# Kernel tuning notes

Measured on AMD Instinct MI355X. Metric: run time of the kernel, lower is better.

## Reference

```python
"""Bidirectional hybrid encoder trunk: DEPTH interleaved pre-norm residual layers.

Layer i uses token mixer (i mod 3): 0 = multi-scale centred pooling mixer (PoolFormer style),
1 = bidirectional chunked gated linear attention (GLA), 2 = grouped-query attention with
per-head q/k RMSNorm and 2-D axial rotary positions, swept in 128-query blocks.
Every branch is Mamba-style gated: a single combined input projection produces the mixer
streams plus a SiLU gate of the branch width that multiplies the mixer output before the
single output projection. Each sub-layer is adaLN-modulated (shift, scale, gate) by a
per-sequence conditioning vector c. A final RMSNorm closes the trunk.

Inputs:  x (BATCH, SEQ, D_MODEL) float32, c (BATCH, D_MODEL) float32, plus weights.
Output:  (BATCH, SEQ, D_MODEL).
"""
import jax, jax.numpy as jnp
from jax import lax

D_MODEL = 2048
BATCH = 4
SEQ = 8192
DEPTH = 4

N_MIXERS = 3
GRID_W = 64
BRANCH_W = D_MODEL
NORM_EPS = 1e-6

POOL_WINDOWS = (2, 4, 8, 16)
N_POOL_GROUPS = 4
POOL_GROUP_DIM = BRANCH_W // N_POOL_GROUPS

GLA_HEADS = 4
GLA_KEY_W = D_MODEL // 2
GLA_VAL_W = BRANCH_W
GLA_DK = GLA_KEY_W // GLA_HEADS
GLA_DV = GLA_VAL_W // GLA_HEADS
GLA_LOWRANK = 16
GLA_TAU = 16.0
GLA_CHUNK = 64

ATTN_HEAD_DIM = 128
ATTN_HEADS = BRANCH_W // ATTN_HEAD_DIM
ATTN_KV_HEADS = 4
ATTN_GROUP = ATTN_HEADS // ATTN_KV_HEADS
ATTN_Q_W = ATTN_HEADS * ATTN_HEAD_DIM
ATTN_KV_W = ATTN_KV_HEADS * ATTN_HEAD_DIM
ATTN_BLOCK = 128
ROPE_AXIS_DIM = ATTN_HEAD_DIM // 2
ROPE_THETA = 10000.0


def rms_norm(x, eps=NORM_EPS):
    xf = x.astype(jnp.float32)
    return (xf * lax.rsqrt(jnp.mean(xf * xf, axis=-1, keepdims=True) + eps)).astype(x.dtype)


def ada_modulation(c, w, b):
    m = jnp.dot(jax.nn.silu(c), w) + b
    shift, scale, gate = jnp.split(m, 3, axis=-1)
    return shift[:, None], scale[:, None], gate[:, None]


def centred_window_mean(u, w):
    """Mean of u over positions [t - w//2, t + w//2 - 1] clipped to the sequence (pad excluded)."""
    T = u.shape[1]
    csum = jnp.cumsum(u.astype(jnp.float32), axis=1)
    P = jnp.concatenate([jnp.zeros_like(csum[:, :1]), csum], axis=1)
    t = jnp.arange(T)
    lo = jnp.maximum(t - w // 2, 0)
    hi = jnp.minimum(t + w // 2, T)
    cnt = (hi - lo).astype(jnp.float32)
    return ((P[:, hi] - P[:, lo]) / cnt[None, :, None]).astype(u.dtype)


def pool_mixer(h, w_in, w_grp, scale, w_out):
    B, T, _ = h.shape
    u, g = jnp.split(h @ w_in, 2, axis=-1)
    ug = u.reshape(B, T, N_POOL_GROUPS, POOL_GROUP_DIM)
    pooled = jnp.stack(
        [centred_window_mean(ug[:, :, i], w) - ug[:, :, i] for i, w in enumerate(POOL_WINDOWS)],
        axis=2)
    y = jnp.einsum('btgc,gcd->btgd', pooled, w_grp).reshape(B, T, BRANCH_W) * scale
    return (y * jax.nn.silu(g)) @ w_out


def gla_chunked_scan(q, k, v, log_a, include_diag):
    """One-direction GLA: S_t = diag(a_t) S_{t-1} + k_t v_t^T, o_t = q_t S_t (inclusive) or
    q_t (S_t - k_t v_t^T) (strict). q,k,log_a: (B,T,H,DK); v: (B,T,H,DV) -> (B,T,H,DV) float32."""
    B, T, H, DK = q.shape
    DV = v.shape[-1]
    nc = T // GLA_CHUNK

    def to_chunks(z):
        return z.astype(jnp.float32).reshape(B, nc, GLA_CHUNK, H, z.shape[-1]).transpose(1, 0, 3, 2, 4)

    qc, kc, vc, ac = to_chunks(q), to_chunks(k), to_chunks(v), to_chunks(log_a)
    mask = jnp.tril(jnp.ones((GLA_CHUNK, GLA_CHUNK), dtype=bool), 0 if include_diag else -1)

    def step(S, inp):
        qi, ki, vi, ai = inp
        b = jnp.cumsum(ai, axis=2)
        o_inter = jnp.einsum('bhcd,bhde->bhce', qi * jnp.exp(b), S)
        diff = b[:, :, :, None, :] - b[:, :, None, :, :]
        decay = jnp.exp(jnp.where(mask[:, :, None], diff, -jnp.inf))
        A = jnp.sum(qi[:, :, :, None, :] * ki[:, :, None, :, :] * decay, axis=-1)
        o_intra = jnp.einsum('bhij,bhje->bhie', A, vi)
        b_last = b[:, :, -1:, :]
        S_new = jnp.exp(b_last[:, :, 0, :])[..., None] * S + jnp.einsum(
            'bhjd,bhje->bhde', ki * jnp.exp(b_last - b), vi)
        return S_new, o_inter + o_intra

    S0 = jnp.zeros((B, H, DK, DV), jnp.float32)
    _, o = lax.scan(step, S0, (qc, kc, vc, ac))
    return o.transpose(1, 0, 3, 2, 4).reshape(B, T, H, DV)


def gla_mixer(h, w_in, fwd_w1, fwd_w2, fwd_b, bwd_w1, bwd_w2, bwd_b, norm_g, w_out):
    B, T, _ = h.shape
    q, k, v, g = jnp.split(h @ w_in, [GLA_KEY_W, 2 * GLA_KEY_W, 2 * GLA_KEY_W + GLA_VAL_W], axis=-1)
    q = (q * GLA_DK ** -0.5).reshape(B, T, GLA_HEADS, GLA_DK)
    k = k.reshape(B, T, GLA_HEADS, GLA_DK)
    v = v.reshape(B, T, GLA_HEADS, GLA_DV)

    def log_decay(w1, w2, b):
        z = ((h @ w1) @ w2 + b).astype(jnp.float32)
        return (jax.nn.log_sigmoid(z) / GLA_TAU).reshape(B, T, GLA_HEADS, GLA_DK)

    rev = lambda z: z[:, ::-1]
    o_fwd = gla_chunked_scan(q, k, v, log_decay(fwd_w1, fwd_w2, fwd_b), include_diag=True)
    o_bwd = rev(gla_chunked_scan(rev(q), rev(k), rev(v), rev(log_decay(bwd_w1, bwd_w2, bwd_b)),
                                 include_diag=False))
    o = (rms_norm(o_fwd + o_bwd) * norm_g).reshape(B, T, GLA_VAL_W).astype(h.dtype)
    return (o * jax.nn.silu(g)) @ w_out


def axial_rope_tables(T):
    rows = T // GRID_W
    t = jnp.arange(T)
    row = (t // GRID_W - rows // 2).astype(jnp.float32)
    col = (t % GRID_W - GRID_W // 2).astype(jnp.float32)
    inv = ROPE_THETA ** (-jnp.arange(0, ROPE_AXIS_DIM, 2, dtype=jnp.float32) / ROPE_AXIS_DIM)
    ang = jnp.concatenate([row[:, None] * inv, col[:, None] * inv], axis=-1)
    return jnp.cos(ang), jnp.sin(ang)


def apply_rope(x, cos, sin):
    """Interleaved-pair rotation; x has the token axis at position 1."""
    shp = (cos.shape[0],) + (1,) * (x.ndim - 3) + (cos.shape[1],)
    cos = cos.reshape(shp).astype(x.dtype)
    sin = sin.reshape(shp).astype(x.dtype)
    xr = x.reshape(x.shape[:-1] + (-1, 2))
    x0, x1 = xr[..., 0], xr[..., 1]
    return jnp.stack([x0 * cos - x1 * sin, x0 * sin + x1 * cos], axis=-1).reshape(x.shape)


def attn_mixer(h, w_in, q_norm_g, k_norm_g, w_out):
    B, T, _ = h.shape
    q, k, v, g = jnp.split(h @ w_in, [ATTN_Q_W, ATTN_Q_W + ATTN_KV_W, ATTN_Q_W + 2 * ATTN_KV_W], axis=-1)
    q = rms_norm(q.reshape(B, T, ATTN_KV_HEADS, ATTN_GROUP, ATTN_HEAD_DIM)) * q_norm_g
    k = rms_norm(k.reshape(B, T, ATTN_KV_HEADS, ATTN_HEAD_DIM)) * k_norm_g
    v = v.reshape(B, T, ATTN_KV_HEADS, ATTN_HEAD_DIM)
    cos, sin = axial_rope_tables(T)
    q = apply_rope(q, cos, sin) * ATTN_HEAD_DIM ** -0.5
    k = apply_rope(k, cos, sin)
    nb = T // ATTN_BLOCK
    qb = q.reshape(B, nb, ATTN_BLOCK, ATTN_KV_HEADS, ATTN_GROUP, ATTN_HEAD_DIM).transpose(1, 0, 2, 3, 4, 5)

    def block(qi):
        s = jnp.einsum('bqkgd,bskd->bkgqs', qi, k, preferred_element_type=jnp.float32)
        p = jax.nn.softmax(s, axis=-1).astype(v.dtype)
        return jnp.einsum('bkgqs,bskd->bqkgd', p, v)

    o = lax.map(block, qb).transpose(1, 0, 2, 3, 4, 5).reshape(B, T, ATTN_Q_W)
    return (o * jax.nn.silu(g)) @ w_out


def setup_inputs(seed: int = 0) -> dict:
    key = jax.random.key(seed)
    ks = iter(jax.random.split(key, 40))
    n_pool = len(range(0, DEPTH, N_MIXERS))
    n_gla = len(range(1, DEPTH, N_MIXERS))
    n_attn = len(range(2, DEPTH, N_MIXERS))
    D = D_MODEL

    def nrm(shape, scale):
        return jax.random.normal(next(ks), shape, jnp.float32) * scale

    def gain(shape):
        return 1.0 + 0.1 * jax.random.normal(next(ks), shape, jnp.float32)

    return {
        "x": nrm((BATCH, SEQ, D), 1.0),
        "c": nrm((BATCH, D), 1.0),
        "w_mod": nrm((DEPTH, D, 3 * D), 0.5 * D ** -0.5),
        "b_mod": nrm((DEPTH, 3 * D), 0.02),
        "pool_w_in": nrm((n_pool, D, 2 * BRANCH_W), D ** -0.5),
        "pool_w_grp": nrm((n_pool, N_POOL_GROUPS, POOL_GROUP_DIM, POOL_GROUP_DIM), POOL_GROUP_DIM ** -0.5),
        "pool_scale": gain((n_pool, BRANCH_W)),
        "pool_w_out": nrm((n_pool, BRANCH_W, D), BRANCH_W ** -0.5),
        "gla_w_in": nrm((n_gla, D, 2 * GLA_KEY_W + 2 * GLA_VAL_W), D ** -0.5),
        "gla_fwd_w1": nrm((n_gla, D, GLA_LOWRANK), D ** -0.5),
        "gla_fwd_w2": nrm((n_gla, GLA_LOWRANK, GLA_KEY_W), GLA_LOWRANK ** -0.5),
        "gla_fwd_b": nrm((n_gla, GLA_KEY_W), 0.1),
        "gla_bwd_w1": nrm((n_gla, D, GLA_LOWRANK), D ** -0.5),
        "gla_bwd_w2": nrm((n_gla, GLA_LOWRANK, GLA_KEY_W), GLA_LOWRANK ** -0.5),
        "gla_bwd_b": nrm((n_gla, GLA_KEY_W), 0.1),
        "gla_norm_g": gain((n_gla, GLA_DV)),
        "gla_w_out": nrm((n_gla, GLA_VAL_W, D), GLA_VAL_W ** -0.5),
        "attn_w_in": nrm((n_attn, D, 2 * ATTN_Q_W + 2 * ATTN_KV_W), D ** -0.5),
        "attn_q_norm_g": gain((n_attn, ATTN_HEAD_DIM)),
        "attn_k_norm_g": gain((n_attn, ATTN_HEAD_DIM)),
        "attn_w_out": nrm((n_attn, ATTN_Q_W, D), ATTN_Q_W ** -0.5),
        "final_norm_g": gain((D,)),
    }


def reference(x, c, w_mod, b_mod, pool_w_in, pool_w_grp, pool_scale, pool_w_out,
              gla_w_in, gla_fwd_w1, gla_fwd_w2, gla_fwd_b, gla_bwd_w1, gla_bwd_w2, gla_bwd_b,
              gla_norm_g, gla_w_out, attn_w_in, attn_q_norm_g, attn_k_norm_g, attn_w_out,
              final_norm_g):
    for i in range(DEPTH):
        shift, scale, gate = ada_modulation(c, w_mod[i], b_mod[i])
        h = rms_norm(x) * (1.0 + scale) + shift
        kind, j = i % N_MIXERS, i // N_MIXERS
        if kind == 0:
            y = pool_mixer(h, pool_w_in[j], pool_w_grp[j], pool_scale[j], pool_w_out[j])
        elif kind == 1:
            y = gla_mixer(h, gla_w_in[j], gla_fwd_w1[j], gla_fwd_w2[j], gla_fwd_b[j],
                          gla_bwd_w1[j], gla_bwd_w2[j], gla_bwd_b[j], gla_norm_g[j], gla_w_out[j])
        else:
            y = attn_mixer(h, attn_w_in[j], attn_q_norm_g[j], attn_k_norm_g[j], attn_w_out[j])
        x = x + gate * y
    return rms_norm(x) * final_norm_g
```

## Files before the change

kernel.hip:

```cpp
#include <hip/hip_runtime.h>
#include <hip/hip_bf16.h>
#include <hip/hip_cooperative_groups.h>
#include <cstdio>
#include <cstdint>
#include <cmath>
namespace cg = cooperative_groups;

constexpr int NB = 4, SEQ = 8192, DM = 2048, MTOK = NB * SEQ;
constexpr float NEPS = 1e-6f;
constexpr size_t MiB = (size_t)1 << 20;
constexpr size_t WS_MOD = 0;
constexpr size_t WS_ROPE = 1 * MiB;
constexpr size_t WS_R = 5 * MiB;
constexpr size_t WS_DL = 9 * MiB;
constexpr size_t WS_W1T = 13 * MiB;
constexpr size_t WS_WB = 16 * MiB;
constexpr size_t WS_HB = 52 * MiB;
constexpr size_t WS_PROJ = 180 * MiB;
constexpr size_t WS_QKK = 564 * MiB;
constexpr size_t WS_END = 948 * MiB;

typedef unsigned short bf16_t;
typedef short bf16x8 __attribute__((ext_vector_type(8)));
typedef float f32x4 __attribute__((ext_vector_type(4)));
typedef unsigned u32x4 __attribute__((ext_vector_type(4)));
typedef unsigned u32x2 __attribute__((ext_vector_type(2)));
#define LAS __attribute__((address_space(3)))

typedef float f32x2 __attribute__((ext_vector_type(2)));
typedef __bf16 bf16x2_t __attribute__((ext_vector_type(2)));
__device__ __forceinline__ unsigned cvt_pk_bf16(float lo, float hi) { f32x2 v = {lo, hi}; bf16x2_t b = __builtin_convertvector(v, bf16x2_t); return __builtin_bit_cast(unsigned, b); }
__device__ __forceinline__ float bf_lo(unsigned w) { return __uint_as_float(w << 16); }
__device__ __forceinline__ float bf_hi(unsigned w) { return __uint_as_float(w & 0xffff0000u); }
__device__ __forceinline__ float bf2f(bf16_t b) { return __uint_as_float(((unsigned)b) << 16); }
__device__ __forceinline__ bf16_t f2bf(float f) { unsigned u = __float_as_uint(f); u += 0x7fffu + ((u >> 16) & 1u); return (bf16_t)(u >> 16); }
__device__ __forceinline__ float silu_f(float v) { return v * __builtin_amdgcn_rcpf(1.f + __builtin_amdgcn_exp2f(-1.4426950408889634f * v)); }
__device__ __forceinline__ float wave_sum(float v) {
#pragma unroll
    for (int o = 1; o < 64; o <<= 1) v += __shfl_xor(v, o);
    return v;
}
__device__ __forceinline__ int opaque_tid() { int t; asm volatile("v_mov_b32 %0, %1" : "=v"(t) : "v"((int)threadIdx.x)); return t; }

namespace pg8 {
#define PG8_LAS __attribute__((address_space(3)))
constexpr int BM = 256, BK = 64, HALF = 128, HTB = HALF * BK * 2  , STAGE_BYTES = 8 * HTB, NXCD = 8, WGM = 8;
__host__ __device__ __forceinline__ int lds_byte(int r, int c) { const int st = (r >> 4) * 2 + (c >> 5), rr = r & 15, cc = c & 31, ob = rr * 64 + cc * 2; return st * 1024 + (ob ^ (((ob >> 9) & 1) << 5)); }
__host__ __device__ __forceinline__ void stage_rc(int b, int& R, int& C) { const int st = b / 1024, sb = b % 1024, swz = sb ^ (((sb >> 9) & 1) << 5); R = (st >> 1) * 16 + swz / 64; C = (st & 1) * 32 + (swz % 64) / 2; }
__host__ __device__ __forceinline__ int perm32(int rho) { const int n = rho >> 4, i = rho & 15; return 8 * (i >> 2) + 4 * n + (i & 3); }
struct Unit { int pm, pn; };
struct Gemm { const bf16_t* A; const bf16_t* Bt; int M, N, K, lda, ldb, grp;
    __device__ __forceinline__ const char* aptr(const Unit& u) const { return (const char*)(A + (size_t)u.pm * BM * lda + (grp ? (size_t)(u.pn >> 1) * K : (size_t)0)); }
    __device__ __forceinline__ const char* bptr(const Unit& u) const { return (const char*)(Bt + (size_t)u.pn * BM * ldb); } };
struct StaticOrder {
    int nM, nN, nwg, G, c;
    __host__ __device__ void init(int M, int N, int G_, int c_) { nM = M / BM; nN = N / BM; nwg = nM * nN; G = G_; c = c_; }
    __host__ __device__ bool next(int i, Unit& u) const {
        const long L = (long)i * G + c; if (L >= nwg) return false;
        int wgid = (int)L; { const int q = nwg / NXCD, r = nwg % NXCD, xcd = wgid % NXCD, off = wgid / NXCD; wgid = (xcd < r ? xcd * (q + 1) : r * (q + 1) + (xcd - r) * q) + off; }
        const int nig = WGM * nN, gid = wgid / nig, fm = gid * WGM, gsz = (nM - fm) < WGM ? (nM - fm) : WGM;
        u.pm = fm + ((wgid % nig) % gsz); u.pn = (wgid % nig) / gsz; return true;
    }
    __device__ __forceinline__ void a_ready(const Unit&) const {}
    __device__ __forceinline__ void done(const Unit&) const {}
};
struct EpiStore {
    static constexpr bool PERM = true, AFTER_DRAIN = false;
    bf16_t* O; int ldc;
    __device__ __forceinline__ void operator()(const f32x4 (&acc)[2][2][4][2], const Unit& u, int wr, int wc, int fr, int fq) const {
        const int row0 = u.pm * BM + wr * 64 + fr, col0 = u.pn * BM + wc * 32 + 8 * fq;
#pragma unroll
        for (int ai = 0; ai < 2; ++ai)
#pragma unroll
            for (int m = 0; m < 4; ++m) { bf16_t* rowp = O + (size_t)(row0 + ai * HALF + m * 16) * ldc + col0;
#pragma unroll
                for (int bj = 0; bj < 2; ++bj) { const f32x4 v0 = acc[ai][bj][m][0], v1 = acc[ai][bj][m][1];
                    u32x4 w; w.x = cvt_pk_bf16(v0[0], v0[1]); w.y = cvt_pk_bf16(v0[2], v0[3]); w.z = cvt_pk_bf16(v1[0], v1[1]); w.w = cvt_pk_bf16(v1[2], v1[3]);
                    *(u32x4*)(rowp + bj * HALF) = w; } }
    }
};
struct EpiPool {
    static constexpr bool PERM = true, AFTER_DRAIN = false;
    bf16_t* O; const bf16_t* G; int ldg; const float* scale;
    __device__ __forceinline__ void operator()(const f32x4 (&acc)[2][2][4][2], const Unit& u, int wr, int wc, int fr, int fq) const {
        const int row0 = u.pm * BM + wr * 64 + fr, col0 = u.pn * BM + wc * 32 + 8 * fq;
        f32x4 sv[2][2];
#pragma unroll
        for (int bj = 0; bj < 2; ++bj)
#pragma unroll
            for (int n = 0; n < 2; ++n) sv[bj][n] = *(const f32x4*)(scale + col0 + bj * HALF + 4 * n);
#pragma unroll
        for (int ai = 0; ai < 2; ++ai)
#pragma unroll
            for (int m = 0; m < 4; ++m) { const size_t row = (size_t)(row0 + ai * HALF + m * 16);
#pragma unroll
                for (int bj = 0; bj < 2; ++bj) { const u32x4 gw = *(const u32x4*)(G + row * ldg + col0 + bj * HALF);
                    const f32x4 v0 = acc[ai][bj][m][0] * sv[bj][0], v1 = acc[ai][bj][m][1] * sv[bj][1];
                    u32x4 w;
                    w.x = cvt_pk_bf16(v0[0] * silu_f(bf_lo(gw.x)), v0[1] * silu_f(bf_hi(gw.x))); w.y = cvt_pk_bf16(v0[2] * silu_f(bf_lo(gw.y)), v0[3] * silu_f(bf_hi(gw.y)));
                    w.z = cvt_pk_bf16(v1[0] * silu_f(bf_lo(gw.z)), v1[1] * silu_f(bf_hi(gw.z))); w.w = cvt_pk_bf16(v1[2] * silu_f(bf_lo(gw.w)), v1[3] * silu_f(bf_hi(gw.w)));
                    *(u32x4*)(O + row * 2048 + col0 + bj * HALF) = w; } }
    }
};
struct EpiRes {
    static constexpr bool PERM = false, AFTER_DRAIN = false;
    const float* xi; float* xo; const float* gate;
    __device__ __forceinline__ void operator()(const f32x4 (&acc)[2][2][4][2], const Unit& u, int wr, int wc, int fr, int fq) const {
        const int row0 = u.pm * BM + wr * 64 + fr, col0 = u.pn * BM + wc * 32 + 4 * fq;
        const float* gp = gate + (size_t)((u.pm * BM) / SEQ) * 6144 + col0;
        f32x4 gv[2][2];
#pragma unroll
        for (int bj = 0; bj < 2; ++bj)
#pragma unroll
            for (int n = 0; n < 2; ++n) gv[bj][n] = *(const f32x4*)(gp + bj * HALF + n * 16);
#pragma unroll
        for (int ai = 0; ai < 2; ++ai)
#pragma unroll
            for (int m = 0; m < 4; ++m) { const size_t off = (size_t)(row0 + ai * HALF + m * 16) * 2048 + col0;
#pragma unroll
                for (int bj = 0; bj < 2; ++bj)
#pragma unroll
                    for (int n = 0; n < 2; ++n) { const f32x4 xv = *(const f32x4*)(xi + off + bj * HALF + n * 16);
                        *(f32x4*)(xo + off + bj * HALF + n * 16) = xv + gv[bj][n] * acc[ai][bj][m][n]; }
                asm volatile("" ::: "memory"); }
    }
};
template <class Epi, class Sched>
__device__ __forceinline__ void gemm_phase(PG8_LAS unsigned char* lds, const Gemm g, const Sched& S, const Epi& E) {
    const int tid = opaque_tid(), wid = __builtin_amdgcn_readfirstlane(tid >> 6), lane = tid & 63, wr = wid >> 2, wc = wid & 3, fr = lane & 15, fq = lane >> 4;
    const int K = g.K, nt = K / BK;
    unsigned voffA[2], voffB[2];
#pragma unroll
    for (int i = 0; i < 2; ++i) { int R, C; stage_rc(tid * 16 + i * 8192, R, C); const int Rb = Epi::PERM ? ((R & ~31) + perm32(R & 31)) : R;
        voffA[i] = (unsigned)(R * g.lda + C) * 2u; voffB[i] = (unsigned)(Rb * g.ldb + C) * 2u; }
    const size_t kstep = (size_t)(BK * 2);
    const size_t hstepA = (size_t)HALF * g.lda * 2, hstepB = (size_t)HALF * g.ldb * 2;
    const unsigned ldsw = (unsigned)wid * 1024u;
    const int aoff = lds_byte(wr * 64 + fr, fq * 8), boff = lds_byte(wc * 32 + fr, fq * 8);
#define PG8_SA(b, h) (((b) * 2 + (h)) * HTB)
#define PG8_SB(b, h) ((4 + (b) * 2 + (h)) * HTB)
#define PG8_STAGE(bufoff, gbase, voff) do { _Pragma("unroll") for (int _i = 0; _i < 2; ++_i) \
        __builtin_amdgcn_global_load_lds((const unsigned*)((const char*)(gbase) + (voff)[_i]), (PG8_LAS unsigned*)(lds + (bufoff) + ldsw + _i * 8192), 16, 0, 0); } while (0)
#define PG8_LDA(dst, b, h) do { _Pragma("unroll") for (int m = 0; m < 4; ++m) _Pragma("unroll") for (int k = 0; k < 2; ++k) dst[m][k] = *(const PG8_LAS bf16x8*)(lds + PG8_SA(b, h) + aoff + m * 2048 + k * 1024); } while (0)
#define PG8_LDB(dst, b, h) do { _Pragma("unroll") for (int n = 0; n < 2; ++n) _Pragma("unroll") for (int k = 0; k < 2; ++k) dst[n][k] = *(const PG8_LAS bf16x8*)(lds + PG8_SB(b, h) + boff + n * 2048 + k * 1024); } while (0)
#define PG8_MMA(ai, bj, At, Bt) do { __builtin_amdgcn_s_setprio(1); _Pragma("unroll") for (int m = 0; m < 4; ++m) _Pragma("unroll") for (int n = 0; n < 2; ++n) _Pragma("unroll") for (int k = 0; k < 2; ++k) \
        acc[ai][bj][m][n] = __builtin_amdgcn_mfma_f32_16x16x32_bf16(Bt[n][k], At[m][k], acc[ai][bj][m][n], 0, 0, 0); __builtin_amdgcn_s_setprio(0); } while (0)
#define PG8_WAIT_V(n) asm volatile("s_waitcnt vmcnt(" #n ")" ::: "memory")
#define PG8_WAIT_L(n) asm volatile("s_waitcnt lgkmcnt(" #n ")" ::: "memory")
#define PG8_BAR __builtin_amdgcn_s_barrier()
#define PG8_SCHED __builtin_amdgcn_sched_barrier(0)
    Unit cur, nxt; int ui = 0;
    if (!S.next(0, cur)) return;
    f32x4 acc[2][2][4][2];
#pragma unroll
    for (int a = 0; a < 2; ++a)
#pragma unroll
        for (int b = 0; b < 2; ++b)
#pragma unroll
            for (int m = 0; m < 4; ++m)
#pragma unroll
                for (int n = 0; n < 2; ++n) acc[a][b][m][n] = (f32x4){0.f, 0.f, 0.f, 0.f};
    bf16x8 At[4][2], B0[2][2], B1[2][2];
    const char* cA = g.aptr(cur); const char* cB = g.bptr(cur);
    S.a_ready(cur);
    PG8_STAGE(PG8_SB(0, 0), cB, voffB); PG8_STAGE(PG8_SA(0, 0), cA, voffA); PG8_STAGE(PG8_SB(0, 1), cB + hstepB, voffB); PG8_STAGE(PG8_SA(0, 1), cA + hstepA, voffA);
    if (wr == 1) PG8_BAR;
    PG8_WAIT_V(4); PG8_BAR;
    PG8_STAGE(PG8_SB(1, 0), cB + kstep, voffB); PG8_STAGE(PG8_SA(1, 0), cA + kstep, voffA); PG8_STAGE(PG8_SB(1, 1), cB + hstepB + kstep, voffB);
// ... 380 lines not shown
            acc0 = mfma16(*(const bf16x8*)(wp + ks * 32), av, acc0); acc1 = mfma16(*(const bf16x8*)(wp + 16 * 2048 + ks * 32), av, acc1); }
        float* rp = R + (size_t)(u * 16 + fr) * 32 + 4 * fq;
        *(f32x4*)rp = acc0; *(f32x4*)(rp + 16) = acc1;
    }
}
__device__ __forceinline__ void phase_gla_prep(const Args& a, LAS unsigned char* lds) {
    LAS float* rl = (LAS float*)lds;
    const int tid = opaque_tid(), dir = __builtin_amdgcn_readfirstlane(tid >> 8), d = tid & 255;
    const bf16_t* proj = (const bf16_t*)(a.ws + WS_PROJ); const float* R = (const float*)(a.ws + WS_R); float* DL = (float*)(a.ws + WS_DL);
    bf16_t* QT = (bf16_t*)(a.ws + WS_QKK) + (size_t)dir * MTOK * 1024; bf16_t* KT = (bf16_t*)(a.ws + WS_QKK + 128 * MiB) + (size_t)dir * MTOK * 1024;
    bf16_t* KH = (bf16_t*)(a.ws + WS_QKK + 256 * MiB);
    const float* w2 = dir ? a.gla_bwd_w2 : a.gla_fwd_w2; const float* bs = dir ? a.gla_bwd_b : a.gla_fwd_b;
    for (int u = blockIdx.x; u < 2048; u += gridDim.x) {
        const int b = u >> 9, cc = (u >> 2) & 127, h = u & 3, col = h * 256 + d; const size_t tok0 = (size_t)b * SEQ + cc * 64;
        *(LAS f32x4*)(rl + tid * 4) = *(const f32x4*)(R + tok0 * 32 + tid * 4);
        float w2c[16];
#pragma unroll
        for (int c = 0; c < 16; ++c) w2c[c] = w2[c * 1024 + col];
        const float bias = bs[col];
        __syncthreads();
        float bb[64]; float run = 0.f;
#pragma unroll
        for (int i = 0; i < 64; ++i) { const int t = dir ? 63 - i : i; float z = bias;
#pragma unroll
            for (int c4 = 0; c4 < 4; ++c4) { const f32x4 rv = *(const LAS f32x4*)(rl + t * 32 + dir * 16 + c4 * 4);
                z += rv.x * w2c[c4 * 4] + rv.y * w2c[c4 * 4 + 1] + rv.z * w2c[c4 * 4 + 2] + rv.w * w2c[c4 * 4 + 3]; }
            const float ls = fminf(z, 0.f) - __logf(1.f + __expf(-fabsf(z)));
            run += ls * 0.0625f; bb[i] = run; }
        const float blast = run;
        bf16_t* khp = KH + ((((size_t)dir * 4 + b) * 128 + cc) * 4 + h) * (256 * 64) + (size_t)d * 64;
#pragma unroll
        for (int gi = 0; gi < 8; ++gi) {
            float kh[8];
#pragma unroll
            for (int q = 0; q < 8; ++q) { const int i = gi * 8 + q, t = dir ? 63 - i : i;
                const float qv = bf2f(proj[(tok0 + t) * 6144 + col]), kv = bf2f(proj[(tok0 + t) * 6144 + 1024 + col]);
                QT[(tok0 + t) * 1024 + col] = f2bf(qv * 0.0625f * __expf(bb[i])); KT[(tok0 + t) * 1024 + col] = f2bf(kv * __expf(-bb[i]));
                kh[q] = kv * __expf(blast - bb[i]); }
            u32x4 o;
            if (dir) { o.x = cvt_pk_bf16(kh[7], kh[6]); o.y = cvt_pk_bf16(kh[5], kh[4]); o.z = cvt_pk_bf16(kh[3], kh[2]); o.w = cvt_pk_bf16(kh[1], kh[0]); }
            else     { o.x = cvt_pk_bf16(kh[0], kh[1]); o.y = cvt_pk_bf16(kh[2], kh[3]); o.z = cvt_pk_bf16(kh[4], kh[5]); o.w = cvt_pk_bf16(kh[6], kh[7]); }
            *(u32x4*)(khp + (dir ? 56 - gi * 8 : gi * 8)) = o;
        }
        DL[(((size_t)dir * 4 + b) * 128 + cc) * 1024 + col] = __expf(blast);
        __syncthreads();
    }
}
constexpr int SC_PQ = 528, SC_PS = 144;
constexpr int SC_QT = 0, SC_KT = SC_QT + 64 * SC_PQ, SC_KH = SC_KT + 64 * SC_PQ, SC_VT = SC_KH + 256 * SC_PS, SC_ST = SC_VT + 64 * SC_PS, SC_AM = SC_ST + 64 * SC_PQ, SC_DL = SC_AM + 64 * SC_PS, SC_END = SC_DL + 1024;
__device__ __forceinline__ bf16x8 frag(const LAS unsigned char* base, int pitch, int row, int ks, int fq) { return *(const LAS bf16x8*)(base + row * pitch + ks * 64 + fq * 16); }
__device__ __forceinline__ void phase_gla_scan(const Args& a, LAS unsigned char* lds) {
    const int tid = opaque_tid(), wave = __builtin_amdgcn_readfirstlane(tid >> 6), lane = tid & 63, fr = lane & 15, fq = lane >> 4;
    const bf16_t* proj = (const bf16_t*)(a.ws + WS_PROJ); const float* DLg = (const float*)(a.ws + WS_DL);
    for (int item = blockIdx.x; item < 256; item += gridDim.x) {
        const int xcd = item & 7, jj = item >> 3, bhd = xcd * 4 + (jj >> 3), es = jj & 7, b = bhd >> 3, h = (bhd >> 1) & 3, dir = bhd & 1;
        const bf16_t* QT = (const bf16_t*)(a.ws + WS_QKK) + (size_t)dir * MTOK * 1024 + h * 256;
        const bf16_t* KT = (const bf16_t*)(a.ws + WS_QKK + 128 * MiB) + (size_t)dir * MTOK * 1024 + h * 256;
        const bf16_t* KH = (const bf16_t*)(a.ws + WS_QKK + 256 * MiB);
        const bf16_t* V = proj + 2048 + h * 512 + es * 64;
        bf16_t* O = dir ? ((bf16_t*)(a.ws + WS_PROJ) + h * 512 + es * 64) : ((bf16_t*)(a.ws + WS_HB) + h * 512 + es * 64); const int ldo = dir ? 6144 : 2048;
        for (int i = tid; i < 64 * SC_PQ / 16; i += 512) *(LAS u32x4*)(lds + SC_ST + i * 16) = (u32x4){0u, 0u, 0u, 0u};
        f32x4 S[2][4];
#pragma unroll
        for (int i = 0; i < 2; ++i)
#pragma unroll
            for (int j = 0; j < 4; ++j) S[i][j] = (f32x4){0.f, 0.f, 0.f, 0.f};
        u32x4 rq[4], rk[4], rkh[4], rv; f32x4 rdl = (f32x4){0.f, 0.f, 0.f, 0.f};
#define SC_LOAD(c) do { const int cc_ = dir ? 127 - (c) : (c); const size_t tok0_ = (size_t)b * SEQ + cc_ * 64; \
        _Pragma("unroll") for (int i_ = 0; i_ < 4; ++i_) { const int idx_ = tid + 512 * i_; rq[i_] = *(const u32x4*)(QT + (tok0_ + (idx_ >> 5)) * 1024 + (idx_ & 31) * 8); rk[i_] = *(const u32x4*)(KT + (tok0_ + (idx_ >> 5)) * 1024 + (idx_ & 31) * 8); } \
        const bf16_t* khc_ = KH + ((((size_t)dir * 4 + b) * 128 + cc_) * 4 + h) * (256 * 64); \
        _Pragma("unroll") for (int i_ = 0; i_ < 4; ++i_) rkh[i_] = *(const u32x4*)(khc_ + (size_t)(tid + 512 * i_) * 8); \
        rv = *(const u32x4*)(V + (tok0_ + (tid >> 3)) * 6144 + (tid & 7) * 8); \
        if (tid < 64) rdl = *(const f32x4*)(DLg + (((size_t)dir * 4 + b) * 128 + cc_) * 1024 + h * 256 + tid * 4); } while (0)
        SC_LOAD(0);
        for (int c = 0; c < 128; ++c) {
            const int cc = dir ? 127 - c : c; const size_t tok0 = (size_t)b * SEQ + cc * 64;
#pragma unroll
            for (int i = 0; i < 4; ++i) { const int idx = tid + 512 * i; *(LAS u32x4*)(lds + SC_QT + (idx >> 5) * SC_PQ + (idx & 31) * 16) = rq[i]; *(LAS u32x4*)(lds + SC_KT + (idx >> 5) * SC_PQ + (idx & 31) * 16) = rk[i];
                *(LAS u32x4*)(lds + SC_KH + (idx >> 3) * SC_PS + (idx & 7) * 16) = rkh[i]; }
            { LAS bf16_t* vt = (LAS bf16_t*)(lds + SC_VT) + ((tid & 7) * 8) * (SC_PS / 2) + (tid >> 3);
              vt[0 * (SC_PS / 2)] = (bf16_t)(rv.x & 0xffffu); vt[1 * (SC_PS / 2)] = (bf16_t)(rv.x >> 16); vt[2 * (SC_PS / 2)] = (bf16_t)(rv.y & 0xffffu); vt[3 * (SC_PS / 2)] = (bf16_t)(rv.y >> 16);
              vt[4 * (SC_PS / 2)] = (bf16_t)(rv.z & 0xffffu); vt[5 * (SC_PS / 2)] = (bf16_t)(rv.z >> 16); vt[6 * (SC_PS / 2)] = (bf16_t)(rv.w & 0xffffu); vt[7 * (SC_PS / 2)] = (bf16_t)(rv.w >> 16); }
            if (tid < 64) *(LAS f32x4*)(lds + SC_DL + tid * 16) = rdl;
            __syncthreads();
            if (c + 1 < 128) SC_LOAD(c + 1);
            const int it = wave >> 1, et0 = (wave & 1) * 2;
            f32x4 oacc[2], am[2];
#pragma unroll
            for (int n = 0; n < 2; ++n) { oacc[n] = (f32x4){0.f, 0.f, 0.f, 0.f}; am[n] = (f32x4){0.f, 0.f, 0.f, 0.f}; }
#pragma unroll
            for (int ks = 0; ks < 8; ++ks) { const bf16x8 fqt = frag(lds + SC_QT, SC_PQ, it * 16 + fr, ks, fq);
#pragma unroll
                for (int n = 0; n < 2; ++n) { oacc[n] = mfma16(frag(lds + SC_ST, SC_PQ, (et0 + n) * 16 + fr, ks, fq), fqt, oacc[n]);
                                              am[n] = mfma16(frag(lds + SC_KT, SC_PQ, (et0 + n) * 16 + fr, ks, fq), fqt, am[n]); } }
#pragma unroll
            for (int n = 0; n < 2; ++n) { const int i = it * 16 + fr, j0 = (et0 + n) * 16 + 4 * fq; float v[4];
#pragma unroll
                for (int r = 0; r < 4; ++r) { const int j = j0 + r; const bool keep = dir ? (j > i) : (j <= i); v[r] = keep ? am[n][r] : 0.f; }
                u32x2 w; w.x = cvt_pk_bf16(v[0], v[1]); w.y = cvt_pk_bf16(v[2], v[3]); *(LAS u32x2*)(lds + SC_AM + i * SC_PS + j0 * 2) = w; }
            __syncthreads();
#pragma unroll
            for (int ks = 0; ks < 2; ++ks) { const bf16x8 fa = frag(lds + SC_AM, SC_PS, it * 16 + fr, ks, fq);
#pragma unroll
                for (int n = 0; n < 2; ++n) oacc[n] = mfma16(frag(lds + SC_VT, SC_PS, (et0 + n) * 16 + fr, ks, fq), fa, oacc[n]); }
#pragma unroll
            for (int n = 0; n < 2; ++n) { u32x2 w; w.x = cvt_pk_bf16(oacc[n][0], oacc[n][1]); w.y = cvt_pk_bf16(oacc[n][2], oacc[n][3]);
                *(u32x2*)(O + (tok0 + it * 16 + fr) * ldo + (et0 + n) * 16 + 4 * fq) = w; }
#pragma unroll
            for (int i = 0; i < 2; ++i) { const f32x4 dl4 = *(const LAS f32x4*)(lds + SC_DL + ((wave * 2 + i) * 16 + 4 * fq) * 4);
#pragma unroll
                for (int j = 0; j < 4; ++j) S[i][j] *= dl4; }
#pragma unroll
            for (int ks = 0; ks < 2; ++ks) {
                bf16x8 fv[4];
#pragma unroll
                for (int j = 0; j < 4; ++j) fv[j] = frag(lds + SC_VT, SC_PS, j * 16 + fr, ks, fq);
#pragma unroll
                for (int i = 0; i < 2; ++i) { const bf16x8 fk = frag(lds + SC_KH, SC_PS, (wave * 2 + i) * 16 + fr, ks, fq);
#pragma unroll
                    for (int j = 0; j < 4; ++j) S[i][j] = mfma16(fk, fv[j], S[i][j]); } }
            __syncthreads();
#pragma unroll
            for (int i = 0; i < 2; ++i)
#pragma unroll
                for (int j = 0; j < 4; ++j) { u32x2 w; w.x = cvt_pk_bf16(S[i][j][0], S[i][j][1]); w.y = cvt_pk_bf16(S[i][j][2], S[i][j][3]);
                    *(LAS u32x2*)(lds + SC_ST + (j * 16 + fr) * SC_PQ + ((wave * 2 + i) * 16 + 4 * fq) * 2) = w; }
        }
        __syncthreads();
#undef SC_LOAD
    }
}
__device__ __forceinline__ void phase_gla_post(bf16_t* hb, const bf16_t* proj, const float* ng) {
    const int tid_ = opaque_tid(), lane = tid_ & 63, wave = __builtin_amdgcn_readfirstlane(tid_ >> 6), gw = blockIdx.x * 8 + wave, NGW = gridDim.x * 8; (void)wave; (void)gw; (void)NGW; (void)lane;
    float g8[8];
#pragma unroll
    for (int q = 0; q < 8; ++q) g8[q] = ng[lane * 8 + q];
    for (int m = gw; m < MTOK; m += NGW) {
#pragma unroll
        for (int hh = 0; hh < 4; ++hh) { const int c = hh * 512 + lane * 8;
            const u32x4 wf = *(const u32x4*)(hb + (size_t)m * 2048 + c), wb = *(const u32x4*)(proj + (size_t)m * 6144 + c), wg = *(const u32x4*)(proj + (size_t)m * 6144 + 4096 + c);
            float o[8] = {bf_lo(wf.x) + bf_lo(wb.x), bf_hi(wf.x) + bf_hi(wb.x), bf_lo(wf.y) + bf_lo(wb.y), bf_hi(wf.y) + bf_hi(wb.y), bf_lo(wf.z) + bf_lo(wb.z), bf_hi(wf.z) + bf_hi(wb.z), bf_lo(wf.w) + bf_lo(wb.w), bf_hi(wf.w) + bf_hi(wb.w)};
            const float g[8] = {bf_lo(wg.x), bf_hi(wg.x), bf_lo(wg.y), bf_hi(wg.y), bf_lo(wg.z), bf_hi(wg.z), bf_lo(wg.w), bf_hi(wg.w)};
            float s = 0.f;
#pragma unroll
            for (int q = 0; q < 8; ++q) s += o[q] * o[q];
            const float rstd = __builtin_amdgcn_rsqf(wave_sum(s) * (1.f / 512.f) + NEPS);
#pragma unroll
            for (int q = 0; q < 8; ++q) o[q] = o[q] * rstd * g8[q] * silu_f(g[q]);
            u32x4 w; w.x = cvt_pk_bf16(o[0], o[1]); w.y = cvt_pk_bf16(o[2], o[3]); w.z = cvt_pk_bf16(o[4], o[5]); w.w = cvt_pk_bf16(o[6], o[7]);
            *(u32x4*)(hb + (size_t)m * 2048 + c) = w; }
    }
}

constexpr int LDS_BYTES = 160 * 1024;
static_assert(SC_END <= LDS_BYTES && (int)attn::SHM_ATTN <= LDS_BYTES && pg8::STAGE_BYTES <= LDS_BYTES, "LDS map");

#define GRID_SYNC() do { asm volatile("s_waitcnt vmcnt(0) lgkmcnt(0)" ::: "memory"); grid.sync(); __builtin_amdgcn_fence(__ATOMIC_ACQUIRE, "agent"); asm volatile("s_waitcnt vmcnt(0)" ::: "memory"); } while (0)
__global__ void __launch_bounds__(512, 2) fwd_megakernel(Args a) {
    extern __shared__ __attribute__((aligned(16))) unsigned char lds_raw[];
    LAS unsigned char* lds = (LAS unsigned char*)lds_raw;
    cg::grid_group grid = cg::this_grid();
    const int G = gridDim.x;
    float* mod = (float*)(a.ws + WS_MOD); float* rc = (float*)(a.ws + WS_ROPE); float* rs = rc + SEQ * 64;
    bf16_t* WB = (bf16_t*)(a.ws + WS_WB); bf16_t* WBG = (bf16_t*)(a.ws + WS_WB + 16 * MiB); bf16_t* WBO = (bf16_t*)(a.ws + WS_WB + 24 * MiB);
    bf16_t* HB = (bf16_t*)(a.ws + WS_HB); bf16_t* PROJ = (bf16_t*)(a.ws + WS_PROJ); bf16_t* YB = (bf16_t*)(a.ws + WS_QKK);

    phase_mod(a, lds, mod);
    __syncthreads();
    phase_rope_table(rc, rs);
    phase_weights(a, 0, lds);
    GRID_SYNC();

#ifndef NLAYERS
#define NLAYERS 4
#endif
    for (int L = 0; L < NLAYERS; ++L) {
        const int kind = L % 3, j = L / 3;
        const float* xin = (L == 0) ? a.x : a.out;
        const float* modL = mod + (size_t)L * 4 * 6144;
        if (L > 0) phase_weights(a, L, lds);
        phase_norm_mod(xin, modL, HB);
        GRID_SYNC();
        if (kind == 0) {
            { pg8::Gemm g{HB, WB, MTOK, 4096, 2048, 2048, 2048, 0}; pg8::StaticOrder S; S.init(MTOK, 4096, G, (int)blockIdx.x);
              pg8::EpiStore E{PROJ, 4096}; pg8::gemm_phase<pg8::EpiStore, pg8::StaticOrder>(lds, g, S, E); }
            GRID_SYNC();
            phase_pool(PROJ, HB);
            GRID_SYNC();
            { pg8::Gemm g{HB, WBG, MTOK, 2048, 512, 2048, 512, 1}; pg8::StaticOrder S; S.init(MTOK, 2048, G, (int)blockIdx.x);
              pg8::EpiPool E{YB, PROJ + 2048, 4096, a.pool_scale + (size_t)j * 2048}; pg8::gemm_phase<pg8::EpiPool, pg8::StaticOrder>(lds, g, S, E); }
            GRID_SYNC();
            { pg8::Gemm g{YB, WBO, MTOK, 2048, 2048, 2048, 2048, 0}; pg8::StaticOrder S; S.init(MTOK, 2048, G, (int)blockIdx.x);
              pg8::EpiRes E{xin, a.out, modL + 4096}; pg8::gemm_phase<pg8::EpiRes, pg8::StaticOrder>(lds, g, S, E); }
            GRID_SYNC();
        } else if (kind == 1) {
            phase_gla_lowrank(HB, (const bf16_t*)(a.ws + WS_W1T), (float*)(a.ws + WS_R));
            { pg8::Gemm g{HB, WB, MTOK, 6144, 2048, 2048, 2048, 0}; pg8::StaticOrder S; S.init(MTOK, 6144, G, (int)blockIdx.x);
              pg8::EpiStore E{PROJ, 6144}; pg8::gemm_phase<pg8::EpiStore, pg8::StaticOrder>(lds, g, S, E); }
            GRID_SYNC();
            phase_gla_prep(a, lds);
            GRID_SYNC();
            phase_gla_scan(a, lds);
            GRID_SYNC();
            phase_gla_post(HB, PROJ, a.gla_norm_g);
            GRID_SYNC();
            { pg8::Gemm g{HB, WBO, MTOK, 2048, 2048, 2048, 2048, 0}; pg8::StaticOrder S; S.init(MTOK, 2048, G, (int)blockIdx.x);
              pg8::EpiRes E{xin, a.out, modL + 4096}; pg8::gemm_phase<pg8::EpiRes, pg8::StaticOrder>(lds, g, S, E); }
            GRID_SYNC();
        } else {
            { pg8::Gemm g{HB, WB, MTOK, 5120, 2048, 2048, 2048, 0}; pg8::StaticOrder S; S.init(MTOK, 5120, G, (int)blockIdx.x);
              pg8::EpiStore E{PROJ, 5120}; pg8::gemm_phase<pg8::EpiStore, pg8::StaticOrder>(lds, g, S, E); }
            GRID_SYNC();
            phase_qknorm_rope(PROJ, a.attn_qg, a.attn_kg, rc, rs);
            GRID_SYNC();
            for (int u = blockIdx.x; u < 2048; u += G) {
                const int bk = u >> 7, b = bk >> 2, kvh = bk & 3, hq = kvh * 4 + ((u >> 5) & 3), qb = u & 31;
                const size_t row0 = (size_t)b * SEQ + qb * 256;
                attn::attn_dense_body<attn::bf16>((const attn::bf16*)(PROJ + row0 * 5120 + hq * 128), (const attn::bf16*)(PROJ + (size_t)b * SEQ * 5120 + 2048 + kvh * 128),
                    (const attn::bf16*)(PROJ + (size_t)b * SEQ * 5120 + 2560 + kvh * 128), PROJ + row0 * 5120 + 3072 + hq * 128, YB + row0 * 2048 + hq * 128, SEQ, (char*)lds_raw);
                __syncthreads();
            }
            GRID_SYNC();
            { pg8::Gemm g{YB, WBO, MTOK, 2048, 2048, 2048, 2048, 0}; pg8::StaticOrder S; S.init(MTOK, 2048, G, (int)blockIdx.x);
              pg8::EpiRes E{xin, a.out, modL + 4096}; pg8::gemm_phase<pg8::EpiRes, pg8::StaticOrder>(lds, g, S, E); }
            GRID_SYNC();
        }
    }
    phase_final_norm(a.out, a.final_g);
}

extern "C" void kernel_launch(void* const* d_in, const int* in_sizes, int n_in, void* d_out, int out_size, void* d_ws, size_t ws_size, hipStream_t stream) {
    static int grid = 0;
    if (grid == 0) {
        if (n_in != 22 || in_sizes[0] != MTOK * DM || out_size != MTOK * DM || ws_size < WS_END) {
            fprintf(stderr, "kernel_launch: unexpected shapes: n_in %d in0 %d out %d ws %zu (need %zu)\n", n_in, n_in > 0 ? in_sizes[0] : -1, out_size, ws_size, (size_t)WS_END); grid = -1; return; }
        int dev = 0, cus = 0, per_cu = 0;
        hipGetDevice(&dev); hipDeviceGetAttribute(&cus, hipDeviceAttributeMultiprocessorCount, dev);
        if (hipFuncSetAttribute((const void*)fwd_megakernel, hipFuncAttributeMaxDynamicSharedMemorySize, LDS_BYTES) != hipSuccess) { fprintf(stderr, "kernel_launch: hipFuncSetAttribute failed\n"); grid = -1; return; }
        if (hipOccupancyMaxActiveBlocksPerMultiprocessor(&per_cu, (const void*)fwd_megakernel, 512, LDS_BYTES) != hipSuccess || per_cu < 1) { fprintf(stderr, "kernel_launch: occupancy query gave %d\n", per_cu); per_cu = 1; }
        (void)hipGetLastError();
        grid = cus;
        fprintf(stderr, "kernel_launch: cus %d per_cu %d grid %d\n", cus, per_cu, grid);
    }
    if (grid < 0) return;
    Args a{};
    const float** p = (const float**)&a;
    for (int i = 0; i < 22; ++i) p[i] = (const float*)d_in[i];
    a.out = (float*)d_out; a.ws = (unsigned char*)d_ws;
    void* args[] = {&a};
    hipError_t e = hipLaunchCooperativeKernel((const void*)fwd_megakernel, dim3(grid), dim3(512), args, LDS_BYTES, stream);
    if (e != hipSuccess) fprintf(stderr, "kernel_launch: cooperative launch failed: %s (grid %d)\n", hipGetErrorString(e), grid);
}
```

Before: 9.418 ms.

## Replace cooperative grid.sync with hierarchical per-XCD atomic barrier

Replaces the cooperative-groups grid barrier with a two-level barrier: blocks first count in on a per-XCD counter, the last arriver per XCD then increments a top-level counter, and a generation word releases everyone. The counters live in workspace that is zeroed each launch, and the per-XCD block counts are discovered once and cached in LDS. This aims to cut cross-die atomic traffic and latency at each of the many phase barriers, at the cost of custom spin/timeout logic with a risk of deadlock or ordering bugs. It also adds compile-time REP_* repetition macros for profiling individual phases; these default to 1 (REP_SYNC to 0), so the normal path runs each phase once.

```diff
diff --git a/kernel.hip b/kernel.hip
--- a/kernel.hip
+++ b/kernel.hip
@@ -14,6 +14,7 @@
 constexpr size_t WS_R = 5 * MiB;
 constexpr size_t WS_DL = 9 * MiB;
 constexpr size_t WS_W1T = 13 * MiB;
+constexpr size_t WS_BAR = 15 * MiB;
 constexpr size_t WS_WB = 16 * MiB;
 constexpr size_t WS_HB = 52 * MiB;
 constexpr size_t WS_PROJ = 180 * MiB;
@@ -700,14 +701,88 @@
     }
 }
 
+#define RLX_AGENT __ATOMIC_RELAXED, __HIP_MEMORY_SCOPE_AGENT
+#define XB_TMO      128
+#define XB_XCNT(j)  (256  + 64 * (j))
+#define XB_XSUB(j)  (1280 + 64 * (j))
+#define XB_XGEN(j)  (2304 + 64 * (j))
+#define XB_TOP      3328
+#define XB_TOPGEN   3392
+#define XCD_BAR_WORDS 3456
+#define XB_SPIN_CAP (1u << 18)
+
+__device__ __forceinline__ unsigned xb_ld(unsigned* p)              { return __hip_atomic_load(p, __ATOMIC_RELAXED, __HIP_MEMORY_SCOPE_AGENT); }
+__device__ __forceinline__ unsigned xb_add(unsigned* p, unsigned v) { return __hip_atomic_fetch_add(p, v, __ATOMIC_RELAXED, __HIP_MEMORY_SCOPE_AGENT); }
+__device__ __forceinline__ unsigned xb_xcc_id() { return (unsigned)__builtin_amdgcn_s_getreg((3 << 11) | 20) & 0xFu; }
+#define XB_SPIN(cond, bar) do { unsigned _sp = 0; while (cond) { __builtin_amdgcn_s_sleep(1); \
+    if ((++_sp & 255u) == 0u) { if (xb_ld(&(bar)[XB_TMO])) break; if (_sp > XB_SPIN_CAP) { atomicAdd(&(bar)[XB_TMO], 1u); break; } } } } while (0)
+
+struct XcdBarrier {
+    unsigned* bar; unsigned x;
+    volatile LAS unsigned* st;
+};
+
+__device__ __forceinline__ XcdBarrier xcd_barrier_post(unsigned* bar, volatile LAS unsigned* st) {
+    XcdBarrier b; b.bar = bar; b.x = xb_xcc_id(); b.st = st;
+    if (threadIdx.x == 0) (void)xb_add(&bar[XB_XCNT(b.x)], 1u);
+    return b;
+}
+__device__ __forceinline__ void xcd_barrier_complete(unsigned* bar, unsigned x, unsigned& nloc, unsigned& nx) {
+    const unsigned G = gridDim.x * gridDim.y * gridDim.z;
+    unsigned sum, cnt, mine, sp = 0u;
+    for (;;) {
+        sum = 0u; cnt = 0u; mine = 0u;
+#pragma unroll
+        for (unsigned j = 0; j < 16; ++j) { const unsigned c = xb_ld(&bar[XB_XCNT(j)]); sum += c; cnt += (c > 0u) ? 1u : 0u; mine = (j == x) ? c : mine; }
+        if (sum == G) break;
+        __builtin_amdgcn_s_sleep(1);
+        if ((++sp & 255u) == 0u) { if (xb_ld(&bar[XB_TMO])) break; if (sp > XB_SPIN_CAP) { atomicAdd(&bar[XB_TMO], 1u); break; } }
+    }
+    nloc = mine > 0u ? mine : 1u; nx = cnt > 0u ? cnt : 1u;
+}
+
+__device__ __forceinline__ void xcd_barrier(const XcdBarrier& b) {
+    asm volatile("s_waitcnt vmcnt(0)" ::: "memory");
+    __syncthreads();
+    if (threadIdx.x == 0) {
+        unsigned* bar = b.bar;
+        __builtin_amdgcn_s_waitcnt(0);
+        unsigned nloc = b.st[0], nx = b.st[1];
+        if (nloc == 0u) { xcd_barrier_complete(bar, b.x, nloc, nx); b.st[0] = nloc; b.st[1] = nx; }
+        const unsigned old = xb_add(&bar[XB_XSUB(b.x)], 1u);
+        const unsigned gen = old / nloc;
+        if (old + 1u == (gen + 1u) * nloc) {
+            __builtin_amdgcn_fence(__ATOMIC_RELEASE, "agent");
+            asm volatile("s_waitcnt vmcnt(0)" ::: "memory");
+            const unsigned og = xb_add(&bar[XB_TOP], 1u);
+            const unsigned tg = og / nx;
+            if (og + 1u == (tg + 1u) * nx) xb_add(&bar[XB_TOPGEN], 1u);
+            else XB_SPIN(xb_ld(&bar[XB_TOPGEN]) == tg, bar);
+            __builtin_amdgcn_fence(__ATOMIC_ACQUIRE, "agent");
+            xb_add(&bar[XB_XGEN(b.x)], 1u);
+            asm volatile("s_waitcnt vmcnt(0)" ::: "memory");
+        } else {
+            XB_SPIN(xb_ld(&bar[XB_XGEN(b.x)]) == gen, bar);
+            __builtin_amdgcn_fence(__ATOMIC_ACQUIRE, "agent");
+            asm volatile("s_waitcnt vmcnt(0)" ::: "memory");
+        }
+    }
+    __syncthreads();
+}
+
+
 constexpr int LDS_BYTES = 160 * 1024;
-static_assert(SC_END <= LDS_BYTES && (int)attn::SHM_ATTN <= LDS_BYTES && pg8::STAGE_BYTES <= LDS_BYTES, "LDS map");
-
-#define GRID_SYNC() do { asm volatile("s_waitcnt vmcnt(0) lgkmcnt(0)" ::: "memory"); grid.sync(); __builtin_amdgcn_fence(__ATOMIC_ACQUIRE, "agent"); asm volatile("s_waitcnt vmcnt(0)" ::: "memory"); } while (0)
+static_assert(SC_END <= LDS_BYTES - 64 && (int)attn::SHM_ATTN <= LDS_BYTES && pg8::STAGE_BYTES <= LDS_BYTES, "LDS map");
+
+#define CG_SYNC() do { asm volatile("s_waitcnt vmcnt(0) lgkmcnt(0)" ::: "memory"); grid.sync(); __builtin_amdgcn_fence(__ATOMIC_ACQUIRE, "agent"); asm volatile("s_waitcnt vmcnt(0)" ::: "memory"); } while (0)
+#define GRID_SYNC() xcd_barrier(xbar)
 __global__ void __launch_bounds__(512, 2) fwd_megakernel(Args a) {
     extern __shared__ __attribute__((aligned(16))) unsigned char lds_raw[];
     LAS unsigned char* lds = (LAS unsigned char*)lds_raw;
     cg::grid_group grid = cg::this_grid();
+    if (threadIdx.x < 16) ((LAS unsigned*)(lds + LDS_BYTES - 64))[threadIdx.x] = 0u;
+    __syncthreads();
+    XcdBarrier xbar = xcd_barrier_post((unsigned*)(a.ws + WS_BAR), (volatile LAS unsigned*)(lds + LDS_BYTES - 64));
     const int G = gridDim.x;
     float* mod = (float*)(a.ws + WS_MOD); float* rc = (float*)(a.ws + WS_ROPE); float* rs = rc + SEQ * 64;
     bf16_t* WB = (bf16_t*)(a.ws + WS_WB); bf16_t* WBG = (bf16_t*)(a.ws + WS_WB + 16 * MiB); bf16_t* WBO = (bf16_t*)(a.ws + WS_WB + 24 * MiB);
@@ -717,39 +792,74 @@
     __syncthreads();
     phase_rope_table(rc, rs);
     phase_weights(a, 0, lds);
-    GRID_SYNC();
+    CG_SYNC();
 
 #ifndef NLAYERS
 #define NLAYERS 4
 #endif
+#ifndef REP_ATTN
+#define REP_ATTN 1
+#endif
+#ifndef REP_SCAN
+#define REP_SCAN 1
+#endif
+#ifndef REP_PREP
+#define REP_PREP 1
+#endif
+#ifndef REP_GEMM0
+#define REP_GEMM0 1
+#endif
+#ifndef REP_POOL
+#define REP_POOL 1
+#endif
+#ifndef REP_SYNC
+#define REP_SYNC 0
+#endif
+#ifndef REP_GRP
+#define REP_GRP 1
+#endif
+#ifndef REP_OUT0
+#define REP_OUT0 1
+#endif
+#ifndef REP_NORM
+#define REP_NORM 1
+#endif
+    for (int rep = 0; rep < REP_SYNC; ++rep) GRID_SYNC();
     for (int L = 0; L < NLAYERS; ++L) {
         const int kind = L % 3, j = L / 3;
         const float* xin = (L == 0) ? a.x : a.out;
         const float* modL = mod + (size_t)L * 4 * 6144;
         if (L > 0) phase_weights(a, L, lds);
+        for (int rep = 0; rep < REP_NORM; ++rep) {
         phase_norm_mod(xin, modL, HB);
-        GRID_SYNC();
+        GRID_SYNC(); }
         if (kind == 0) {
+            for (int rep = 0; rep < REP_GEMM0; ++rep) {
             { pg8::Gemm g{HB, WB, MTOK, 4096, 2048, 2048, 2048, 0}; pg8::StaticOrder S; S.init(MTOK, 4096, G, (int)blockIdx.x);
               pg8::EpiStore E{PROJ, 4096}; pg8::gemm_phase<pg8::EpiStore, pg8::StaticOrder>(lds, g, S, E); }
-            GRID_SYNC();
+            GRID_SYNC(); }
+            for (int rep = 0; rep < REP_POOL; ++rep) {
             phase_pool(PROJ, HB);
-            GRID_SYNC();
+            GRID_SYNC(); }
+            for (int rep = 0; rep < REP_GRP; ++rep) {
             { pg8::Gemm g{HB, WBG, MTOK, 2048, 512, 2048, 512, 1}; pg8::StaticOrder S; S.init(MTOK, 2048, G, (int)blockIdx.x);
               pg8::EpiPool E{YB, PROJ + 2048, 4096, a.pool_scale + (size_t)j * 2048}; pg8::gemm_phase<pg8::EpiPool, pg8::StaticOrder>(lds, g, S, E); }
-            GRID_SYNC();
+            GRID_SYNC(); }
+            for (int rep = 0; rep < (L == 0 ? REP_OUT0 : 1); ++rep) {
             { pg8::Gemm g{YB, WBO, MTOK, 2048, 2048, 2048, 2048, 0}; pg8::StaticOrder S; S.init(MTOK, 2048, G, (int)blockIdx.x);
               pg8::EpiRes E{xin, a.out, modL + 4096}; pg8::gemm_phase<pg8::EpiRes, pg8::StaticOrder>(lds, g, S, E); }
-            GRID_SYNC();
+            GRID_SYNC(); }
         } else if (kind == 1) {
             phase_gla_lowrank(HB, (const bf16_t*)(a.ws + WS_W1T), (float*)(a.ws + WS_R));
             { pg8::Gemm g{HB, WB, MTOK, 6144, 2048, 2048, 2048, 0}; pg8::StaticOrder S; S.init(MTOK, 6144, G, (int)blockIdx.x);
               pg8::EpiStore E{PROJ, 6144}; pg8::gemm_phase<pg8::EpiStore, pg8::StaticOrder>(lds, g, S, E); }
             GRID_SYNC();
+            for (int rep = 0; rep < REP_PREP; ++rep) {
             phase_gla_prep(a, lds);
-            GRID_SYNC();
+            GRID_SYNC(); }
+            for (int rep = 0; rep < REP_SCAN; ++rep) {
             phase_gla_scan(a, lds);
-            GRID_SYNC();
+            GRID_SYNC(); }
             phase_gla_post(HB, PROJ, a.gla_norm_g);
             GRID_SYNC();
             { pg8::Gemm g{HB, WBO, MTOK, 2048, 2048, 2048, 2048, 0}; pg8::StaticOrder S; S.init(MTOK, 2048, G, (int)blockIdx.x);
@@ -761,6 +871,7 @@
             GRID_SYNC();
             phase_qknorm_rope(PROJ, a.attn_qg, a.attn_kg, rc, rs);
             GRID_SYNC();
+            for (int rep = 0; rep < REP_ATTN; ++rep) {
             for (int u = blockIdx.x; u < 2048; u += G) {
                 const int bk = u >> 7, b = bk >> 2, kvh = bk & 3, hq = kvh * 4 + ((u >> 5) & 3), qb = u & 31;
                 const size_t row0 = (size_t)b * SEQ + qb * 256;
@@ -768,7 +879,7 @@
                     (const attn::bf16*)(PROJ + (size_t)b * SEQ * 5120 + 2560 + kvh * 128), PROJ + row0 * 5120 + 3072 + hq * 128, YB + row0 * 2048 + hq * 128, SEQ, (char*)lds_raw);
                 __syncthreads();
             }
-            GRID_SYNC();
+            GRID_SYNC(); }
             { pg8::Gemm g{YB, WBO, MTOK, 2048, 2048, 2048, 2048, 0}; pg8::StaticOrder S; S.init(MTOK, 2048, G, (int)blockIdx.x);
               pg8::EpiRes E{xin, a.out, modL + 4096}; pg8::gemm_phase<pg8::EpiRes, pg8::StaticOrder>(lds, g, S, E); }
             GRID_SYNC();
@@ -795,6 +906,7 @@
     const float** p = (const float**)&a;
     for (int i = 0; i < 22; ++i) p[i] = (const float*)d_in[i];
     a.out = (float*)d_out; a.ws = (unsigned char*)d_ws;
+    if (hipMemsetAsync((char*)d_ws + WS_BAR, 0, 16384, stream) != hipSuccess) { fprintf(stderr, "kernel_launch: memset of the barrier words failed\n"); return; }
     void* args[] = {&a};
     hipError_t e = hipLaunchCooperativeKernel((const void*)fwd_megakernel, dim3(grid), dim3(512), args, LDS_BYTES, stream);
     if (e != hipSuccess) fprintf(stderr, "kernel_launch: cooperative launch failed: %s (grid %d)\n", hipGetErrorString(e), grid);
```

New measurement: 8.891 ms. 1.06x faster.
